# Performance work log

Measured on AMD Instinct MI355X. Metric: run time of the kernel, lower is better.

## Reference

```python
import math
import jax, jax.numpy as jnp
from jax import lax

D_MODEL = 4096
BATCH = 32
SEQ = 256
DEPTH = 2
DEC_BATCH = 4
DEC_SEQ = 1024

GRID_W = 64
N_MIXERS = 2
N_RWKV_LAYERS = (DEPTH + 1) // 2
N_GDN_LAYERS = DEPTH // 2
RWKV_HEAD = 64
RWKV_HEADS = D_MODEL // RWKV_HEAD
RWKV_LORA_W = 128
RWKV_LORA_A = 128
RWKV_GN_EPS = 64e-5
GDN_HEAD_K = 128
GDN_HEAD_V = 128
GDN_HEADS = D_MODEL // GDN_HEAD_V
GDN_CONV = 3
GDN_CHUNK = 64
NORM_EPS = 1e-6
L2_EPS = 1e-6


def rms_norm(x, w):
    xf = x.astype(jnp.float32)
    y = xf * lax.rsqrt(jnp.mean(xf * xf, axis=-1, keepdims=True) + NORM_EPS)
    return (y * w.astype(jnp.float32)).astype(x.dtype)


def l2_normalize(x):
    xf = x.astype(jnp.float32)
    return xf * lax.rsqrt(jnp.sum(xf * xf, axis=-1, keepdims=True) + L2_EPS)


def modulation(cond, w_ada, b_ada):
    m = jnp.matmul(jax.nn.silu(cond), w_ada) + b_ada
    shift, scale, gate = jnp.split(m[:, None, :], 3, axis=-1)
    return shift, scale, gate


def seq_shift(h):
    half = h.shape[-1] // 2
    prev = jnp.pad(h[:, :-1, :half], ((0, 0), (1, 0), (0, 0)))
    nxt = jnp.pad(h[:, 1:, half:], ((0, 0), (0, 1), (0, 0)))
    return jnp.concatenate([prev, nxt], axis=-1)


def grid_shift(h):
    B, T, D = h.shape
    rows = T // GRID_W
    g = h.reshape(B, rows, GRID_W, D)
    q = D // 4
    left = jnp.pad(g[:, :, :-1, :q], ((0, 0), (0, 0), (1, 0), (0, 0)))
    right = jnp.pad(g[:, :, 1:, q:2 * q], ((0, 0), (0, 0), (0, 1), (0, 0)))
    up = jnp.pad(g[:, :-1, :, 2 * q:3 * q], ((0, 0), (1, 0), (0, 0), (0, 0)))
    down = jnp.pad(g[:, 1:, :, 3 * q:], ((0, 0), (0, 1), (0, 0), (0, 0)))
    return jnp.concatenate([left, right, up, down], axis=-1).reshape(B, T, D)


def wkv7_scan(s_init, r, w, k, v, kk, b, reverse):
    def step(S, inp):
        r_t, w_t, k_t, v_t, kk_t, b_t = inp
        S = (S * w_t[:, :, None, :]
             - jnp.einsum('bhvk,bhk->bhv', S, kk_t)[..., None] * b_t[:, :, None, :]
             + v_t[..., None] * k_t[:, :, None, :])
        return S, jnp.einsum('bhvk,bhk->bhv', S, r_t)
    xs = tuple(jnp.swapaxes(t, 0, 1) for t in (r, w, k, v, kk, b))
    S, y = lax.scan(step, s_init, xs, reverse=reverse)
    return S, jnp.swapaxes(y, 0, 1)


def rwkv7_mix(h, h_shift, s0, mu, w_in, w0, w1, w2, a0, a1, a2, k_k, k_a, r_k, ln_w, ln_b, w_out):
    B, T, D = h.shape
    H, K = RWKV_HEADS, RWKV_HEAD
    f32 = jnp.float32
    heads = lambda t: t.astype(f32).reshape(t.shape[:-1] + (H, K))
    xx = h_shift - h
    x_rkvz = h[None] + xx[None] * mu[:4, None, None, :]
    r, k, v, z = jnp.einsum('pbtd,pde->pbte', x_rkvz, w_in)
    x_w = h + xx * mu[4]
    x_a = h + xx * mu[5]
    w_log = (w0[:, None, None, :] + jnp.einsum(
        'zbtl,zld->zbtd', jnp.tanh(jnp.einsum('btd,zdl->zbtl', x_w, w1)), w2)).astype(f32)
    decay = jnp.exp(-jnp.exp(-jax.nn.softplus(-w_log) - 0.5))
    iclr = jax.nn.sigmoid((a0[:, None, None, :] + jnp.einsum(
        'zbtl,zld->zbtd', jnp.einsum('btd,zdl->zbtl', x_a, a1), a2)).astype(f32))
    r_h, v_h, iclr_h, decay_h = heads(r), heads(v), heads(iclr), heads(decay)
    kk = l2_normalize(heads(k * k_k))
    k_dir = heads(k)[None] * (1.0 + (iclr_h - 1.0) * heads(k_a))
    b_dir = kk[None] * iclr_h
    s_f, y_f = wkv7_scan(s0[:, 0].astype(f32), r_h, decay_h[0], k_dir[0], v_h, kk, b_dir[0], False)
    s_b, y_b = wkv7_scan(s0[:, 1].astype(f32), r_h, decay_h[1], k_dir[1], v_h, kk, b_dir[1], True)
    y = y_f + y_b
    mean = jnp.mean(y, axis=-1, keepdims=True)
    var = jnp.mean(jnp.square(y - mean), axis=-1, keepdims=True)
    y = ((y - mean) * lax.rsqrt(var + RWKV_GN_EPS)).reshape(B, T, D) * ln_w.astype(f32) + ln_b.astype(f32)
    bonus = jnp.einsum('bthk,zbthk,zhk->bth', r_h, k_dir, r_k.astype(f32))
    y = y + (bonus[..., None] * v_h).reshape(B, T, D)
    out = jnp.matmul((y * jax.nn.silu(z.astype(f32))).astype(h.dtype), w_out)
    return out, s_f, s_b


def chunk_gated_delta(q, k, v, g, beta, s_init):
    B, T, H, DK = q.shape
    DV = v.shape[-1]
    C = GDN_CHUNK
    N = T // C

    def chunks(t):
        t = t.reshape((B, N, C, H) + t.shape[3:])
        return jnp.swapaxes(jnp.swapaxes(t, 0, 1), 2, 3)

    q, k, v, g, beta = (chunks(t) for t in (q, k, v, g, beta))
    gc = jnp.cumsum(g, axis=-1)
    tril = jnp.tril(jnp.ones((C, C), bool))
    strict = jnp.tril(jnp.ones((C, C), bool), -1)
    diff = gc[..., :, None] - gc[..., None, :]
    decay = jnp.where(tril, jnp.exp(jnp.where(tril, diff, 0.0)), 0.0)
    k_beta = k * beta[..., None]
    L = jnp.where(strict, jnp.einsum('nbhik,nbhjk->nbhij', k_beta, k) * decay, 0.0)
    eye = jnp.eye(C, dtype=jnp.float32)
    rhs = jnp.concatenate([v * beta[..., None], k_beta * jnp.exp(gc)[..., None]], axis=-1)
    sol = lax.linalg.triangular_solve(eye + L, rhs, left_side=True, lower=True, unit_diagonal=True)
    u, w = sol[..., :DV], sol[..., DV:]
    qk = jnp.where(tril, jnp.einsum('nbhik,nbhjk->nbhij', q, k) * decay, 0.0)

    def step(S, inp):
        q_c, k_c, u_c, w_c, qk_c, gc_c = inp
        v_new = u_c - jnp.einsum('bhck,bhkv->bhcv', w_c, S)
        o = (jnp.einsum('bhck,bhkv->bhcv', q_c * jnp.exp(gc_c)[..., None], S)
             + jnp.einsum('bhij,bhjv->bhiv', qk_c, v_new))
        g_last = gc_c[..., -1:]
        S = (S * jnp.exp(g_last)[..., None]
             + jnp.einsum('bhck,bhcv->bhkv', k_c * jnp.exp(g_last - gc_c)[..., None], v_new))
        return S, o

    S, o = lax.scan(step, s_init, (q, k, u, w, qk, gc))
    o = jnp.swapaxes(jnp.swapaxes(o, 2, 3), 0, 1).reshape(B, T, H, DV)
    return S, o


def centred_conv(x, w):
    pad = GDN_CONV // 2
    T = x.shape[1]
    xp = jnp.pad(x, ((0, 0), (pad, pad), (0, 0)))
    return sum(xp[:, j:j + T] * w[j] for j in range(GDN_CONV))


def gdn_mix(h, s0, w_in, conv_w, w_ab, A_log, dt_bias, norm_w, w_out):
    B, T, D = h.shape
    H, DK, DV = GDN_HEADS, GDN_HEAD_K, GDN_HEAD_V
    f32 = jnp.float32
    qkvz = jnp.matmul(h, w_in)
    n_qkv = 2 * H * DK + H * DV
    qkv = jax.nn.silu(centred_conv(qkvz[..., :n_qkv], conv_w))
    z = qkvz[..., n_qkv:]
    q = l2_normalize(qkv[..., :H * DK].reshape(B, T, H, DK)) * (DK ** -0.5)
    k = l2_normalize(qkv[..., H * DK:2 * H * DK].reshape(B, T, H, DK))
    v = qkv[..., 2 * H * DK:].astype(f32).reshape(B, T, H, DV)
    ab = jnp.matmul(h, w_ab).astype(f32).reshape(B, T, 2, 2, H)
    g = -jnp.exp(A_log.astype(f32)) * jax.nn.softplus(ab[:, :, :, 0] + dt_bias.astype(f32))
    beta = jax.nn.sigmoid(ab[:, :, :, 1])
    s_f, o_f = chunk_gated_delta(q, k, v, g[:, :, 0], beta[:, :, 0], s0[:, 0].astype(f32))
    rev = lambda t: jnp.flip(t, axis=1)
    s_b, o_b = chunk_gated_delta(rev(q), rev(k), rev(v), rev(g[:, :, 1]), rev(beta[:, :, 1]),
                                 s0[:, 1].astype(f32))
    o = o_f + rev(o_b)
    o = o * lax.rsqrt(jnp.mean(o * o, axis=-1, keepdims=True) + NORM_EPS) * norm_w.astype(f32)
    o = o.reshape(B, T, H * DV) * jax.nn.silu(z.astype(f32))
    return jnp.matmul(o.astype(h.dtype), w_out), s_f, s_b


def setup_inputs(seed: int = 0) -> dict:
    key = jax.random.key(seed)
    ks = iter(jax.random.split(key, 48))

    def nrm(shape, scale):
        return jax.random.normal(next(ks), shape, jnp.float32) * scale

    def unif(shape, lo, hi):
        return jax.random.uniform(next(ks), shape, jnp.float32, lo, hi)

    D = D_MODEL
    NA, NB = N_RWKV_LAYERS, N_GDN_LAYERS
    Hr, Kr = RWKV_HEADS, RWKV_HEAD
    Hg, DK, DV = GDN_HEADS, GDN_HEAD_K, GDN_HEAD_V
    s_in = D ** -0.5
    decay_speed = -6.5 + 5.0 * (jnp.arange(D, dtype=jnp.float32) / (D - 1)) ** 0.85
    dt = jnp.exp(unif((NB, 2, Hg), math.log(1e-3), math.log(1e-1)))
    dt_bias = dt + jnp.log(-jnp.expm1(-dt))
    a_log = jnp.log(unif((NB, 2, Hg), 1.0, 16.0))
    return {
        'x_prompt': nrm((BATCH, SEQ, D), 1.0),
        'x_sample': nrm((DEC_BATCH, DEC_SEQ, D), 1.0),
        'state_rwkv': nrm((DEC_BATCH, NA, 2, Hr, Kr, Kr), 0.5),
        'state_gdn': nrm((DEC_BATCH, NB, 2, Hg, DK, DV), 0.3),
        'c': nrm((DEC_BATCH, D), 1.0),
        'c_ctx': nrm((D,), 1.0),
        'ada_w': nrm((DEPTH, D, 3 * D), 0.5 * s_in),
        'ada_b': nrm((DEPTH, 3 * D), 0.02),
        'norm_w': 1.0 + nrm((DEPTH, D), 0.05),
        'final_norm_w': 1.0 + nrm((D,), 0.05),
        'rwkv_mu': unif((NA, 6, D), 0.0, 1.0),
        'rwkv_w_in': nrm((NA, 4, D, D), s_in),
        'rwkv_w0': decay_speed + nrm((NA, 2, D), 0.1),
        'rwkv_w1': nrm((NA, 2, D, RWKV_LORA_W), s_in),
        'rwkv_w2': nrm((NA, 2, RWKV_LORA_W, D), 0.1 * RWKV_LORA_W ** -0.5),
        'rwkv_a0': nrm((NA, 2, D), 0.1),
        'rwkv_a1': nrm((NA, 2, D, RWKV_LORA_A), s_in),
        'rwkv_a2': nrm((NA, 2, RWKV_LORA_A, D), 0.1 * RWKV_LORA_A ** -0.5),
        'rwkv_k_k': 0.85 + nrm((NA, D), 0.02),
        'rwkv_k_a': 1.0 + nrm((NA, D), 0.02),
        'rwkv_r_k': nrm((NA, 2, Hr, Kr), 0.1),
        'rwkv_ln_w': 1.0 + nrm((NA, D), 0.05),
        'rwkv_ln_b': nrm((NA, D), 0.02),
        'rwkv_w_out': nrm((NA, D, D), s_in),
        'gdn_w_in': nrm((NB, D, 2 * Hg * DK + 2 * Hg * DV), s_in),
        'gdn_conv': nrm((NB, GDN_CONV, 2 * Hg * DK + Hg * DV), 0.5),
        'gdn_w_ab': nrm((NB, D, 4 * Hg), s_in),
        'gdn_A_log': a_log,
        'gdn_dt_bias': dt_bias,
        'gdn_norm_w': 1.0 + nrm((NB, DV), 0.05),
        'gdn_w_out': nrm((NB, Hg * DV, D), s_in),
    }


def reference(x_prompt, x_sample, state_rwkv, state_gdn, c, c_ctx, ada_w, ada_b, norm_w, final_norm_w,
              rwkv_mu, rwkv_w_in, rwkv_w0, rwkv_w1, rwkv_w2, rwkv_a0, rwkv_a1, rwkv_a2, rwkv_k_k, rwkv_k_a,
              rwkv_r_k, rwkv_ln_w, rwkv_ln_b, rwkv_w_out,
              gdn_w_in, gdn_conv, gdn_w_ab, gdn_A_log, gdn_dt_bias, gdn_norm_w, gdn_w_out):
    n_ctx = x_prompt.shape[0]
    xp, xs = x_prompt, x_sample
    new_rwkv, new_gdn = [], []
    for i in range(DEPTH):
        j = i // N_MIXERS
        sh_p, sc_p, gt_p = modulation(c_ctx[None, :], ada_w[i], ada_b[i])
        sh_s, sc_s, gt_s = modulation(c, ada_w[i], ada_b[i])
# ... rest of the reference not shown
```

## Files before the change

### kernel.hip

```cpp
#include <hip/hip_runtime.h>
#include <cstdio>
#include <cstdint>
namespace pg8 {
#define PG8_LAS __attribute__((address_space(3)))
typedef unsigned short bf16_t;
typedef short bf16x8 __attribute__((ext_vector_type(8)));
typedef float f32x4 __attribute__((ext_vector_type(4)));
typedef unsigned u32x4 __attribute__((ext_vector_type(4)));
constexpr int BM = 256, BK = 64, HALF = 128, HTB = HALF * BK * 2  , STAGE_BYTES = 8 * HTB, NXCD = 8, WGM = 8;

__host__ __device__ __forceinline__ int lds_byte(int r, int c) { const int st = (r >> 4) * 2 + (c >> 5), rr = r & 15, cc = c & 31, ob = rr * 64 + cc * 2; return st * 1024 + (ob ^ (((ob >> 9) & 1) << 5)); }
__host__ __device__ __forceinline__ void stage_rc(int b, int& R, int& C) { const int st = b / 1024, sb = b % 1024, swz = sb ^ (((sb >> 9) & 1) << 5); R = (st >> 1) * 16 + swz / 64; C = (st & 1) * 32 + (swz % 64) / 2; }
__host__ __device__ __forceinline__ int perm32(int rho) { const int n = rho >> 4, i = rho & 15; return 8 * (i >> 2) + 4 * n + (i & 3); }

struct Unit { int pm, pn, k0, nt; };
struct Gemm { const bf16_t* A; const bf16_t* Bt; int M, N, K; };

__device__ __forceinline__ unsigned cvt_pk_bf16(float lo, float hi) { unsigned r; asm volatile("v_cvt_pk_bf16_f32 %0, %1, %2" : "=v"(r) : "v"(lo), "v"(hi)); return r; }

template <class Epi, class Sched, bool ALIGN_EPI = false, bool SP2 = false>
__device__ __forceinline__ void gemm_phase(PG8_LAS unsigned char* lds, const Gemm g, const Sched& S, const Epi& E) {
    const int tid = threadIdx.x, wid = __builtin_amdgcn_readfirstlane(tid >> 6), lane = tid & 63, wr = wid >> 2, wc = wid & 3, fr = lane & 15, fq = lane >> 4;
    const int K = g.K;
    unsigned voffA[2], voffB[2];
// ... 344 lines not shown
    }
    asm volatile("" ::: "memory");
    {
        f32x16 p[3];
#pragma unroll
        for (int t = 0; t < 3; ++t) p[t] = ltri_tile(NI, N2I, t, lane);
#pragma unroll
        for (int t = 0; t < 3; ++t)
#pragma unroll
            for (int r = 0; r < 16; ++r) sacc[t][r] -= p[t][r];
    }
    asm volatile("" ::: "memory");
#pragma unroll
    for (int t = 0; t < 3; ++t) ltri_store1(SI, t, sacc[t], lane);
    asm volatile("" ::: "memory");
}


__device__ __forceinline__ void inv_stepA(LAS unsigned char* LF, LAS unsigned char* DD, int lane) {
    const int b = lane >> 4;
    unsigned lfa = (unsigned)(size_t)LF + (unsigned)b * (16u * 272u + 64u); asm volatile("" : "+v"(lfa));
    LAS unsigned char* lf = (LAS unsigned char*)(size_t)lfa;
    int c_o = lane & 15; asm volatile("" : "+v"(c_o));
    float Td[16];
#pragma unroll
    for (int i = 0; i < 16; ++i) {
        float a0 = (c_o == i) ? 1.f : 0.f, a1 = 0.f, a2 = 0.f, a3 = 0.f;
#pragma unroll
        for (int j4 = 0; j4 < (i + 3) / 4; ++j4) { const f32x4 l = *(const LAS f32x4*)(lf + i * 272 + j4 * 16);
            if (4 * j4 + 0 < i) a0 -= l.x * Td[4 * j4 + 0]; if (4 * j4 + 1 < i) a1 -= l.y * Td[4 * j4 + 1]; if (4 * j4 + 2 < i) a2 -= l.z * Td[4 * j4 + 2]; if (4 * j4 + 3 < i) a3 -= l.w * Td[4 * j4 + 3]; }
        Td[i] = (a0 + a1) + (a2 + a3);
    }
    asm volatile("" ::: "memory");
    LAS unsigned char* dd = DD + lane * 2 + b * (16 * 144);
#pragma unroll
    for (int ii = 0; ii < 16; ++ii) *(LAS bf16*)(dd + ii * 144) = (bf16)(cvtpk(Td[ii], 0.f) & 0xffffu);
}
__device__ __forceinline__ void inv_zero_offdiag(LAS unsigned char* DD, int w, int lane) {
    const int bi = lane >> 4, bj = (bi + w) & 3; LAS unsigned char* p = DD + lane * 144 + bj * 32;
    *(LAS v4u*)p = (v4u){0u, 0u, 0u, 0u}; *(LAS v4u*)(p + 16) = (v4u){0u, 0u, 0u, 0u};
}
__device__ __forceinline__ f32x16 ltri_tile_rt(LAS unsigned char* X, LAS unsigned char* Y, int t, int lane) {
    f32x16 acc = zero16();
    const int mb = t ? 32 : 0, nb = (t == 2) ? 32 : 0;
    if (t != 2) {
#pragma unroll
        for (int ks = 0; ks < 2; ++ks) acc = MFMA32(frag_tr(Y, 144, 16 * ks, nb, lane), frag_row(X, 144, mb, ks, lane), acc);
    }
    if (t != 0) {
#pragma unroll
        for (int ks = 2; ks < 4; ++ks) acc = MFMA32(frag_tr(Y, 144, 16 * ks, nb, lane), frag_row(X, 144, mb, ks, lane), acc);
    }
    return acc;
}

namespace rk {
constexpr int P = 144, IMG = 64 * P;
constexpr int O_KKD = 0, O_RD = IMG, O_BI = 2 * IMG, O_KI = 3 * IMG, O_KET = 4 * IMG, O_BET = 5 * IMG, O_VT = 6 * IMG  , O_AKK = 7 * IMG, O_UT = 7 * IMG  ,
              O_ARB = 8 * IMG, O_ARK = 9 * IMG, O_T = 10 * IMG, O_XT = 11 * IMG, O_HT = 12 * IMG, O_LF = 13 * IMG, PLF = 272, O_GAM = O_LF + 64 * PLF, O_WTOT = O_GAM + 256, O_END = O_WTOT + 2048;
static_assert(O_END <= 143360, "rwkv chunk LDS map");
}
struct RkStep { int row0, T, h, d, n, nch; const float* sinit; float* sfin; };
__device__ __forceinline__ bool rk_unit(int u, RkStep& s, const float* state_rwkv, float* RS) {
    if (u >= 4608) return false;
    if (u < 512) { const int bl = u >> 7, rem = u & 127; s.h = rem >> 1; s.d = rem & 1; s.row0 = MC + bl * 1024; s.T = 1024; s.nch = 16; s.sinit = state_rwkv + ((size_t)(bl * 2 + s.d) * 64 + s.h) * 4096; s.sfin = nullptr; }
    else { const int ct = u - 512, b = ct >> 7, rem = ct & 127; s.h = rem >> 1; s.d = rem & 1; s.row0 = b * 256; s.T = 256; s.nch = 4; s.sinit = nullptr; s.sfin = RS + ((size_t)(b * 2 + s.d) * 64 + s.h) * 4096; }
    s.n = 0; return true;
}
__device__ __forceinline__ int rk_row(const RkStep& s, int tau) { const int tt = s.n * 64 + tau; return s.row0 + (s.d ? (s.T - 1 - tt) : tt); }

__device__ __forceinline__ void rwkv_chunk_phase(LAS unsigned char* lds, int tid, int lane, int wave, int bx, int G, const bf16* RKVZ, const bf16* LWIC, const float* k_k, const float* k_a,
                                                 const float* state_rwkv, float* RS, bf16* YF, bf16* YB,
                                                 const float* gw_in, const float* gw_ab, const float* gw_out, bf16* WIN1, bf16* GOUT1) {
    using namespace rk;
    RkStep st;
    int u = bx;
    bool have = rk_unit(u, st, state_rwkv, RS);
    v4u qr, qk, qv, qw, qi; qr = qk = qv = qw = qi = (v4u){0u, 0u, 0u, 0u};
    if (have) { const size_t o = (size_t)rk_row(st, 8 * wave + (lane >> 3)) * D + st.h * 64 + (lane & 7) * 8;
        qr = *(const v4u*)(RKVZ + o); qk = *(const v4u*)(RKVZ + (size_t)M * D + o); qv = *(const v4u*)(RKVZ + (size_t)2 * M * D + o); qw = *(const v4u*)(LWIC + (size_t)st.d * M * D + o); qi = *(const v4u*)(LWIC + (size_t)(2 + st.d) * M * D + o); }
    f32x16 hacc = zero16();
    const int tb = (wave & 3) >> 1, vb = wave & 1;
    const int lane_in = lane; float kkc = 0.f, kac = 0.f;
    float tv[32]; bf16* tdst = nullptr; bool tpend = false; int tslot = 0;
#define TR_ITEMS 161
#define TR_FINISH() do { if (tpend) { _Pragma("unroll") for (int k_ = 0; k_ < 32; ++k_) asm volatile("" : "+v"(tv[k_])); \
        _Pragma("unroll") for (int q_ = 0; q_ < 4; ++q_) { v4u w_; w_.x = cvtpk(tv[8 * q_], tv[8 * q_ + 1]); w_.y = cvtpk(tv[8 * q_ + 2], tv[8 * q_ + 3]); w_.z = cvtpk(tv[8 * q_ + 4], tv[8 * q_ + 5]); w_.w = cvtpk(tv[8 * q_ + 6], tv[8 * q_ + 7]); *(v4u*)(tdst + 8 * q_) = w_; } \
        tpend = false; } } while (0)
#define TR_START() do { const int slot_ = tslot * 2 + (wave >> 2); ++tslot; if (slot_ < TR_ITEMS) { const int item_ = bx * TR_ITEMS + slot_, nb_ = item_ >> 7, k0_ = (item_ & 127) * 32; const float* src_; int ns_; \
        if (nb_ < 256) { src_ = gw_in + (size_t)k0_ * 16384 + nb_ * 64 + lane_in; ns_ = 16384; tdst = WIN1 + (size_t)(nb_ * 64 + lane_in) * 4096 + k0_; } \
        else if (nb_ < 258) { src_ = gw_ab + (size_t)k0_ * 128 + (nb_ - 256) * 64 + lane_in; ns_ = 128; tdst = WIN1 + (size_t)(16384 + (nb_ - 256) * 64 + lane_in) * 4096 + k0_; } \
        else { src_ = gw_out + (size_t)k0_ * 4096 + (nb_ - 258) * 64 + lane_in; ns_ = 4096; tdst = GOUT1 + (size_t)((nb_ - 258) * 64 + lane_in) * 4096 + k0_; } \
        _Pragma("unroll") for (int k_ = 0; k_ < 32; ++k_) tv[k_] = __builtin_nontemporal_load(src_ + (size_t)k_ * ns_); tpend = true; } } while (0)
    while (have) {
        int lane = lane_in; asm volatile("" : "+v"(lane));
        const int hh = lane >> 5, l31 = lane & 31;
        if (st.n == 0) { const int c = st.h * 64 + lane; kkc = k_k[c]; kac = k_a[c]; }
        if (st.n == 0 && wave >= 4) {
            if (st.sinit) {
#pragma unroll
                for (int g = 0; g < 4; ++g) { const f32x4 v = *(const f32x4*)(st.sinit + (size_t)(vb * 32 + l31) * 64 + tb * 32 + 8 * g + 4 * hh); hacc[4 * g] = v.x; hacc[4 * g + 1] = v.y; hacc[4 * g + 2] = v.z; hacc[4 * g + 3] = v.w; }
            } else hacc = zero16();
            store_tile_T(lds + O_HT, P, vb * 32, tb * 32, hacc, lane);
        }
        float fr[8], fk[8], fw[8], fi[8];
        {
            asm volatile("" : "+v"(qr), "+v"(qk), "+v"(qv), "+v"(qw), "+v"(qi));
            const int ro = (8 * wave + (lane >> 3)) * P + (lane & 7) * 16;
            *(LAS v4u*)(lds + O_RD + ro) = qr; *(LAS v4u*)(lds + O_KKD + ro) = qk; *(LAS v4u*)(lds + O_BI + ro) = qw; *(LAS v4u*)(lds + O_KI + ro) = qi; *(LAS v4u*)(lds + O_VT + ro) = qv;
#pragma unroll
            for (int i = 0; i < 8; ++i) { const int a = (8 * wave + i) * P + lane * 2;
                fr[i] = bf2f(*(const LAS bf16*)(lds + O_RD + a)); fk[i] = bf2f(*(const LAS bf16*)(lds + O_KKD + a)); fw[i] = bf2f(*(const LAS bf16*)(lds + O_BI + a)); fi[i] = bf2f(*(const LAS bf16*)(lds + O_KI + a)); }
            asm volatile("" ::: "memory");
        }
        float gl[8]; { float run = 0.f;
#pragma unroll
            for (int i = 0; i < 8; ++i) { run += fw[i]; gl[i] = run; } }
        ((LAS float*)(lds + O_WTOT))[wave * 64 + lane] = gl[7];
        LDS_BAR();
        float prefix = 0.f, gtot = 0.f;
#pragma unroll
        for (int w2 = 0; w2 < 8; ++w2) { const float t = ((LAS float*)(lds + O_WTOT))[w2 * 64 + lane]; if (w2 < wave) prefix += t; gtot += t; }
        {
            float ket[8], bet[8];
            float eprev = __expf(prefix);
            const float egt = __expf(gtot); if (wave == 0) ((LAS float*)(lds + O_GAM))[lane] = egt;
#pragma unroll
            for (int i = 0; i < 8; ++i) {
                const float Gi = prefix + gl[i];
                const float kkv = fk[i] * kkc; const float nrm = wave_sum_dpp(kkv * kkv); const float kk = kkv * rsqrtf(nrm + 1e-6f);
                const float bb = kk * fi[i], kt = fk[i] * (1.f + (fi[i] - 1.f) * kac);
                const float eG = __expf(Gi), enG = __builtin_amdgcn_rcpf(eG), eC = egt * enG;
                const int tau = 8 * wave + i;
                *(LAS bf16*)(lds + O_KKD + tau * P + lane * 2) = (bf16)cvtpk(kk * eprev, 0.f);
                *(LAS bf16*)(lds + O_RD + tau * P + lane * 2) = (bf16)cvtpk(fr[i] * eG, 0.f);
                *(LAS bf16*)(lds + O_BI + tau * P + lane * 2) = (bf16)cvtpk(bb * enG, 0.f);
                *(LAS bf16*)(lds + O_KI + tau * P + lane * 2) = (bf16)cvtpk(kt * enG, 0.f);
                ket[i] = kt * eC; bet[i] = -bb * eC; eprev = eG;
            }
            v4u w;
            w.x = cvtpk(ket[0], ket[1]); w.y = cvtpk(ket[2], ket[3]); w.z = cvtpk(ket[4], ket[5]); w.w = cvtpk(ket[6], ket[7]); *(LAS v4u*)(lds + O_KET + lane * P + 16 * wave) = w;
            w.x = cvtpk(bet[0], bet[1]); w.y = cvtpk(bet[2], bet[3]); w.z = cvtpk(bet[4], bet[5]); w.w = cvtpk(bet[6], bet[7]); *(LAS v4u*)(lds + O_BET + lane * P + 16 * wave) = w;
        }
        LDS_BAR();
        RkStep nx = st; bool nhave = true; int nu = u;
        if (st.n + 1 < st.nch) nx.n = st.n + 1; else { nu = u + G; nhave = rk_unit(nu, nx, state_rwkv, RS); }
        if (nhave) { const size_t o = (size_t)rk_row(nx, 8 * wave + (lane >> 3)) * D + nx.h * 64 + (lane & 7) * 8;
            qr = *(const v4u*)(RKVZ + o); qk = *(const v4u*)(RKVZ + (size_t)M * D + o); qv = *(const v4u*)(RKVZ + (size_t)2 * M * D + o); qw = *(const v4u*)(LWIC + (size_t)nx.d * M * D + o); qi = *(const v4u*)(LWIC + (size_t)(2 + nx.d) * M * D + o); }
#define RK_TILE(mat_, kind_) do { const int mat = (mat_), sb = ((kind_) == 1) ? 1 : 0, tbb = ((kind_) == 0) ? 0 : 1; \
            LAS unsigned char* srcS = lds + ((mat & 1) ? O_KI : O_BI); LAS unsigned char* srcT = lds + ((mat & 2) ? O_RD : O_KKD); \
            f32x16 acc = zero16(); \
            _Pragma("unroll") for (int ks = 0; ks < 4; ++ks) acc = MFMA32(frag_row(srcS, P, sb * 32, ks, lane), frag_row(srcT, P, tbb * 32, ks, lane), acc); \
            const int t = tbb * 32 + l31; \
            LAS unsigned char* dst = lds + (mat == 0 ? O_T   : (mat == 1 ? O_AKK : (mat == 2 ? O_ARB : O_ARK))); \
            if (sb == tbb) {                                                \
                const int dlt = l31 - 4 * hh; \
                _Pragma("unroll") for (int i = 0; i < 16; ++i) { const int ci = (i & 3) + 8 * (i >> 2); const bool keep = (mat < 2) ? (ci < dlt) : (ci <= dlt); acc[i] = keep ? (mat == 2 ? -acc[i] : acc[i]) : 0.f; } \
                if (mat == 0) {                                             \
                    _Pragma("unroll") for (int g = 0; g < 4; ++g) *(LAS f32x4*)(lds + O_LF + t * PLF + (sb * 32 + 8 * g + 4 * hh) * 4) = (f32x4){acc[4 * g], acc[4 * g + 1], acc[4 * g + 2], acc[4 * g + 3]}; \
                    _Pragma("unroll") for (int i = 0; i < 16; ++i) { const int ci = (i & 3) + 8 * (i >> 2) + 4 * hh; if ((ci >> 4) == (l31 >> 4)) acc[i] = 0.f; } \
                } \
            } else if (mat == 2) { _Pragma("unroll") for (int i = 0; i < 16; ++i) acc[i] = -acc[i]; } \
            store_tile_T(dst, P, tbb * 32, sb * 32, acc, lane); } while (0)
        RK_TILE((wave < 3) ? 0 : (wave < 6 ? 2 : 1), (wave < 6) ? (wave % 3) : (wave - 6));
        LDS_BAR();
        f32x16 yacc = zero16(), isacc = zero16();
        if (wave == 3) inv_stepA(lds + O_LF, lds + O_BI, lane);
        asm volatile("" ::: "memory");
#define RK_XTILE() do { \
            f32x16 acc = zero16(); \
_Pragma("unroll") \
            for (int ks = 0; ks < 4; ++ks) { if (ks < 2 * (tb + 1)) acc = MFMA32(frag_row(lds + O_AKK, P, tb * 32, ks, lane), frag_tr(lds + O_VT, P, 16 * ks, vb * 32, lane), acc); } \
_Pragma("unroll") \
            for (int ks = 0; ks < 4; ++ks) acc = MFMA32(frag_row(lds + O_KKD, P, tb * 32, ks, lane), frag_row(lds + O_HT, P, vb * 32, ks, lane), acc); \
            store_tile_T(lds + O_XT, P, vb * 32, tb * 32, acc, lane); } while (0)
        if (wave >= 4) RK_TILE((wave == 4) ? 1 : 3, (wave == 4) ? 2 : (wave - 5));
#define RK_YPART() do { \
            _Pragma("unroll") for (int ks = 0; ks < 4; ++ks) yacc = MFMA32(frag_row(lds + O_HT, P, vb * 32, ks, lane), frag_row(lds + O_RD, P, tb * 32, ks, lane), yacc); } while (0)
        if (wave < 3) { inv_zero_offdiag(lds + O_BI, wave + 1, lane); RK_YPART(); }
        LDS_BAR();
        if (wave == 3) RK_YPART();
        if (wave >= 4) RK_XTILE();
        if ((wave & 3) == 3) { TR_FINISH(); TR_START(); }
        if (wave < 3) { const f32x16 p_ = ltri_tile_rt(lds + O_BI, lds + O_T, wave, lane); ltri_store1(lds + O_KI, wave, p_, lane);
#pragma unroll
            for (int r = 0; r < 16; ++r) isacc[r] = ((wave != 1 && l31 == crow(r, hh)) ? 1.f : 0.f) - p_[r]; }
        LDS_BAR();
        if (wave < 3) { const f32x16 p_ = ltri_tile_rt(lds + O_KI, lds + O_KI, wave, lane); ltri_store1(lds + O_LF, wave, p_, lane);
#pragma unroll
            for (int r = 0; r < 16; ++r) isacc[r] += p_[r]; }
        LDS_BAR();
        if (wave < 3) { const f32x16 p_ = ltri_tile_rt(lds + O_KI, lds + O_LF, wave, lane);
#pragma unroll
            for (int r = 0; r < 16; ++r) isacc[r] -= p_[r];
            ltri_store1(lds + O_T, wave, isacc, lane); }
        LDS_BAR();
        if (wave < 3) { const f32x16 p_ = ltri_tile_rt(lds + O_T, lds + O_BI, wave, lane); ltri_store1(lds + O_KI, wave, p_, lane); }
#undef RK_YPART
#undef RK_XTILE
#undef RK_TILE
        LDS_BAR();
        if (wave >= 4) {
            f32x16 acc = zero16();
#pragma unroll
            for (int ks = 0; ks < 4; ++ks) { if (ks < 2 * (tb + 1)) acc = MFMA32(frag_row(lds + O_KI, P, tb * 32, ks, lane), frag_row(lds + O_XT, P, vb * 32, ks, lane), acc); }
            store_tile_T(lds + O_UT, P, vb * 32, tb * 32, acc, lane);
        }
        LDS_BAR();
        if (wave < 4) {
#pragma unroll
            for (int ks = 0; ks < 4; ++ks) { if (ks < 2 * (tb + 1)) { yacc = MFMA32(frag_tr(lds + O_VT, P, 16 * ks, vb * 32, lane), frag_row(lds + O_ARK, P, tb * 32, ks, lane), yacc);
                                                                      yacc = MFMA32(frag_row(lds + O_UT, P, vb * 32, ks, lane), frag_row(lds + O_ARB, P, tb * 32, ks, lane), yacc); } }
            bf16* Yd = (st.d ? YB : YF) + (size_t)rk_row(st, tb * 32 + l31) * D + st.h * 64 + vb * 32 + 4 * hh;
#pragma unroll
// ... 50 lines not shown
    }
    f32x16 sacc[2]; sacc[0] = zero16(); sacc[1] = zero16();
    const int ib = wave >> 2, vb = wave & 3;
    const int db = wave >> 1, vb2 = 2 * (wave & 1);
    while (have) {
        int lane = lane_in; asm volatile("" : "+v"(lane));
        const int hh = lane >> 5, l31 = lane & 31;
        if (st.n == 0) {
#pragma unroll
            for (int t = 0; t < 2; ++t) {
                if (st.sinit) {
#pragma unroll
                    for (int r = 0; r < 16; ++r) sacc[t][r] = st.sinit[(size_t)(db * 32 + crow(r, hh)) * 128 + (vb2 + t) * 32 + l31];
                } else sacc[t] = zero16();
                store_tile_T(lds + O_ST, P128, (vb2 + t) * 32, db * 32, sacc[t], lane);
            }
        }
#pragma unroll
        for (int e = 0; e < 2; ++e) { const int p = tid + 512 * e, r = p >> 4, ch = p & 15;
            *(LAS v4u*)(lds + O_Q + r * P128 + ch * 16) = pq[e]; *(LAS v4u*)(lds + O_K + r * P128 + ch * 16) = pkk[e]; *(LAS v4u*)(lds + O_V + r * P128 + ch * 16) = pvv[e]; }
        if (wave == 0) {
            const float x = wave_incl_scan_dpp(pg);
            const float glast = __builtin_bit_cast(float, __builtin_amdgcn_readlane(__builtin_bit_cast(int, x), 63));
            ((LAS float*)(lds + V_GC))[lane] = x; ((LAS float*)(lds + V_BETA))[lane] = pb; ((LAS float*)(lds + V_EGC))[lane] = __expf(x); ((LAS float*)(lds + V_ELAST))[lane] = __expf(glast - x);
            if (lane == 0) ((LAS float*)(lds + V_EGL))[0] = __expf(glast);
        }
        LDS_BAR();
        GdStep nx = st; bool nhave = true; int nu = u;
        if (st.n + 1 < st.nch) nx.n = st.n + 1; else { nu = u + G; nhave = gd_unit(nu, nx, state_gdn, GS); }
        if (nhave) {
#pragma unroll
            for (int e = 0; e < 2; ++e) { const int p = tid + 512 * e, r = p >> 4, ch = p & 15; const bf16* src = QKVc + (size_t)gd_row(nx, r) * 12288 + nx.h * 128 + ch * 8;
                pq[e] = *(const v4u*)src; pkk[e] = *(const v4u*)(src + 4096); pvv[e] = *(const v4u*)(src + 8192); }
            if (wave == 0) { const size_t o = (size_t)gd_row(nx, lane) * 128 + nx.d * 64 + nx.h; pg = GB[o]; pb = GB[o + 32]; }
        }
        {
            const int mat = wave >> 2, ib2 = (wave >> 1) & 1, jb = wave & 1;
            if (jb <= ib2) {
                f32x16 acc = zero16();
#pragma unroll
                for (int ks = 0; ks < 8; ++ks) acc = MFMA32(frag_row(lds + O_K, P128, jb * 32, ks, lane), frag_row(lds + (mat ? O_Q : O_K), P128, ib2 * 32, ks, lane), acc);
                const int i = ib2 * 32 + l31; const float gi = ((LAS float*)(lds + V_GC))[i]; const float bi = mat ? 1.f : ((LAS float*)(lds + V_BETA))[i];
                const bool diag = (jb == ib2);
#pragma unroll
                for (int g = 0; g < 4; ++g) { const f32x4 gj = *(const LAS f32x4*)(lds + V_GC + (jb * 32 + 8 * g + 4 * hh) * 4);
#pragma unroll
                    for (int e = 0; e < 4; ++e) { const int j = jb * 32 + 8 * g + 4 * hh + e; const bool keep = !diag || (mat ? (j <= i) : (j < i));
                        const float ex = __expf(fminf(gi - gj[e], 0.f)); acc[4 * g + e] = keep ? acc[4 * g + e] * ex * bi : 0.f; } }
                if (mat == 0) {
                    if (diag) {
#pragma unroll
                        for (int g = 0; g < 4; ++g) *(LAS f32x4*)(lds + O_LF + i * PLF + (jb * 32 + 8 * g + 4 * hh) * 4) = (f32x4){acc[4 * g], acc[4 * g + 1], acc[4 * g + 2], acc[4 * g + 3]};
#pragma unroll
                        for (int r = 0; r < 16; ++r) { const int j = jb * 32 + crow(r, hh); if ((j >> 4) == (i >> 4)) acc[r] = 0.f; }
                    }
                    store_tile_T(lds + O_LOFF, P64, ib2 * 32, jb * 32, acc, lane);
                } else store_tile_T(lds + O_QK, P64, ib2 * 32, jb * 32, acc, lane);
            }
        }
        LDS_BAR();
        if (wave == 3) inv_stepA(lds + O_LF, lds + O_DD, lane);
        asm volatile("" ::: "memory");
        f32x16 oacc = zero16(), isacc = zero16();
#define GD_QS() do { \
        _Pragma("unroll") for (int ks = 0; ks < 8; ++ks) oacc = MFMA32(frag_row(lds + O_ST, P128, vb * 32, ks, lane), frag_row(lds + O_Q, P128, ib * 32, ks, lane), oacc); \
        { const float eg = ((LAS float*)(lds + V_EGC))[ib * 32 + l31]; _Pragma("unroll") for (int r = 0; r < 16; ++r) oacc[r] *= eg; } } while (0)
        if (wave < 3) inv_zero_offdiag(lds + O_DD, wave + 1, lane);
        if (wave != 3) GD_QS();
        LDS_BAR();
        if (wave == 3) GD_QS();
        if (wave < 3) { const f32x16 p_ = ltri_tile_rt(lds + O_DD, lds + O_LOFF, wave, lane); ltri_store1(lds + O_NI, wave, p_, lane);
// ... 58 lines not shown
                for (int t = 0; t < 2; ++t)
#pragma unroll
                    for (int r = 0; r < 16; ++r) st.sfin[(size_t)(db * 32 + crow(r, hh)) * 128 + (vb2 + t) * 32 + l31] = sacc[t][r];
            }
        }
        LDS_BAR();
        st = nx; have = nhave; u = nu;
    }
}

struct MultiOrder {
    int G, c;
    int nA, nNA, pmStrideA, pnStrideA;
    int nB, pmBaseB, pnBaseB;
    int ntFull, ksplit;
    __device__ __forceinline__ bool next(int i, pg8::Unit& u) const {
        const int L = i * G + c; const int perA = NPAN * nNA, totA = nA * perA, perB = NPAN * ksplit;
        if (L >= totA + nB * perB) return false;
        int pm, pn, k0 = 0, nt = ntFull;
        if (L < totA) {
            const int g = L / perA; int wgid = L - g * perA;
            if (G == 256) {
                const int ii = wgid >> 8, cc = wgid & 255, xcd = cc & 7, j = cc >> 3, s = ii * 8 + xcd, ncb = nNA >> 2, grp = s / ncb, cb = s - grp * ncb;
                pm = g * pmStrideA + (NPAN / 8 - 1 - grp) * 8 + (j & 7);
                pn = g * pnStrideA + cb * 4 + (j >> 3);
            } else {
            { const int nwg = perA, q = nwg / 8, r = nwg % 8, xcd = wgid % 8, off = wgid / 8; wgid = (xcd < r ? xcd * (q + 1) : r * (q + 1) + (xcd - r) * q) + off; }
            const int nig = 8 * nNA, gid = wgid / nig, fm = gid * 8, gsz = (NPAN - fm) < 8 ? (NPAN - fm) : 8;
            pm = g * pmStrideA + fm + ((wgid % nig) % gsz); pn = g * pnStrideA + (wgid % nig) / gsz;
            }
        } else {
            const int l = L - totA; const int gB = l / perB, rem = l - gB * perB, pmm = rem / ksplit, kq = rem - pmm * ksplit;
            pm = pmBaseB + gB * NPAN + pmm; pn = pnBaseB + gB; nt = ntFull / ksplit; k0 = kq * nt * 64;
        }
        u = pg8::Unit{pm, pn, k0, nt}; return true;
    }
    __device__ __forceinline__ void a_ready(const pg8::Unit&) const {}
    __device__ __forceinline__ void done(const pg8::Unit&) const {}
};

typedef pg8::f32x4 A4;
__device__ __forceinline__ float red8(float v) { v += __shfl_xor(v, 1); v += __shfl_xor(v, 2); v += __shfl_xor(v, 4); return v; }
__device__ __forceinline__ void bf8(v4u w, f32x4& lo, f32x4& hi) { v2u a; a.x = w.x; a.y = w.y; lo = bf4(a); a.x = w.z; a.y = w.w; hi = bf4(a); }
__device__ __forceinline__ v4u pk8(f32x4 lo, f32x4 hi) { v4u r; r.x = pk2(lo.x, lo.y); r.y = pk2(lo.z, lo.w); r.z = pk2(hi.x, hi.y); r.w = pk2(hi.z, hi.w); return r; }
struct EpiP2 {
    static constexpr bool PERM = true, AFTER_DRAIN = false;
    bf16* RKVZ; bf16* MID;
    __device__ __forceinline__ void operator()(const A4 (&acc)[2][2][4][2], const pg8::Unit& u, int wr, int wc, int fr, int fq) const {
// ... 8 lines not shown
                        w.x = pg8::cvt_pk_bf16(v0[0], v0[1]); w.y = pg8::cvt_pk_bf16(v0[2], v0[3]); w.z = pg8::cvt_pk_bf16(v1[0], v1[1]); w.w = pg8::cvt_pk_bf16(v1[2], v1[3]);
                        __builtin_nontemporal_store(w, (v4u*)(rowp + bj * 128)); } }
        } else {
            const int g2 = u.pn - 64;
            const int row0 = (u.pm - (4 + g2) * NPAN) * 256 + wr * 64 + fr, col0 = wc * 32 + 8 * fq;
#pragma unroll
            for (int ai = 0; ai < 2; ++ai)
#pragma unroll
                for (int m = 0; m < 4; ++m)
#pragma unroll
                    for (int bj = 0; bj < 2; ++bj) { A4 v0 = acc[ai][bj][m][0], v1 = acc[ai][bj][m][1];
                        if (g2 == 0) { for (int e = 0; e < 4; ++e) { v0[e] = 1.f - 2.f * __builtin_amdgcn_rcpf(1.f + __expf(2.f * v0[e])); v1[e] = 1.f - 2.f * __builtin_amdgcn_rcpf(1.f + __expf(2.f * v1[e])); } }
                        v4u w; w.x = pg8::cvt_pk_bf16(v0[0], v0[1]); w.y = pg8::cvt_pk_bf16(v0[2], v0[3]); w.z = pg8::cvt_pk_bf16(v1[0], v1[1]); w.w = pg8::cvt_pk_bf16(v1[2], v1[3]);
                        *(v4u*)(MID + ((size_t)(g2 * 2 + bj) * M + row0 + ai * 128 + m * 16) * 128 + col0) = w; }
        }
    }
};
struct EpiP3 {
    static constexpr bool PERM = true, AFTER_DRAIN = false;
    bf16* LWIC; const float* w0; const float* a0;
    __device__ __forceinline__ void operator()(const A4 (&acc)[2][2][4][2], const pg8::Unit& u, int wr, int wc, int fr, int fq) const {
        const int gi = u.pn >> 4;
        const int row0 = u.pm * 256 + wr * 64 + fr, col0 = (u.pn & 15) * 256 + wc * 32 + 8 * fq;
        const float* bias = (gi < 2 ? w0 + gi * D : a0 + (gi - 2) * D) + col0; const float osc = gi < 2 ? -0.6065306597126334f : 1.f;
        A4 bv[2][2];
#pragma unroll
        for (int bj = 0; bj < 2; ++bj)
#pragma unroll
            for (int n = 0; n < 2; ++n) bv[bj][n] = *(const A4*)(bias + bj * 128 + 4 * n);
#pragma unroll
        for (int ai = 0; ai < 2; ++ai)
#pragma unroll
            for (int m = 0; m < 4; ++m) { bf16* rowp = LWIC + (size_t)(row0 + ai * 128 + m * 16) * D + col0;
#pragma unroll
                for (int bj = 0; bj < 2; ++bj) { A4 v0 = acc[ai][bj][m][0] + bv[bj][0], v1 = acc[ai][bj][m][1] + bv[bj][1];
                    for (int e = 0; e < 4; ++e) { v0[e] = osc * sigmoidf_(v0[e]); v1[e] = osc * sigmoidf_(v1[e]); }
                    v4u w; w.x = pg8::cvt_pk_bf16(v0[0], v0[1]); w.y = pg8::cvt_pk_bf16(v0[2], v0[3]); w.z = pg8::cvt_pk_bf16(v1[0], v1[1]); w.w = pg8::cvt_pk_bf16(v1[2], v1[3]);
                    *(v4u*)(rowp + bj * 128) = w; asm volatile("" ::: "memory"); }
                }
    }
};
template <bool SRC_BF16, bool OUT_BF16>
struct EpiRes {
    static constexpr bool PERM = true, AFTER_DRAIN = false;
    const void* srcC; const void* srcL;
    void* out; const float* mod;
    __device__ __forceinline__ void operator()(const A4 (&acc)[2][2][4][2], const pg8::Unit& u, int wr, int wc, int fr, int fq) const {
// ... 239 lines not shown
        for (int b = 0; b < 6; ++b) {
            v4u nx[8];
#pragma unroll
            for (int k = 0; k < 8; ++k) { const int j = 8 * b + 10 + k; nx[k] = (v4u){0u, 0u, 0u, 0u}; if (b < 5 && m0 - 1 + j < M) nx[k] = *(const v4u*)(base + (size_t)j * 16384); }
#pragma unroll
            for (int r = 0; r < 8; ++r) {
                const int m = m0 + 8 * b + r; int t, T; if (m < MC) { t = m & 255; T = 256; } else { t = (m - MC) & 1023; T = 1024; }
                f32x4 x1a, x1b, x0a, x0b, x2a, x2b; bf8(w[r + 1], x1a, x1b); bf8(w[r], x0a, x0b); bf8(w[r + 2], x2a, x2b);
                if (t == 0) { x0a = (f32x4){0.f, 0.f, 0.f, 0.f}; x0b = x0a; }
                if (t == T - 1) { x2a = (f32x4){0.f, 0.f, 0.f, 0.f}; x2b = x2a; }
                f32x4 ya = silu4(w0a * x0a + w1a * x1a + w2a * x2a), yb = silu4(w0b * x0b + w1b * x1b + w2b * x2b);
                if (it < 16) { const float ss = red16(sum4(ya * ya) + sum4(yb * yb)); const float scl = rsqrtf(ss + 1e-6f) * qs; ya = ya * scl; yb = yb * scl; }
                *(v4u*)(QKVc + (size_t)m * 12288 + c) = pk8(ya, yb);
            }
            w[0] = w[8]; w[1] = w[9];
#pragma unroll
            for (int k = 0; k < 8; ++k) w[2 + k] = nx[k];
        }
    }
    for (int m = gw; m < M; m += NGW) {
        const int dir = lane >> 5, hh = lane & 31; float a = 0.f, b = 0.f;
#pragma unroll
        for (int kq = 0; kq < 4; ++kq) { a += AB[((size_t)kq * M + m) * 128 + dir * 64 + hh]; b += AB[((size_t)kq * M + m) * 128 + dir * 64 + 32 + hh]; }
        GB[(size_t)m * 128 + dir * 64 + hh] = -__expf(A_log[dir * 32 + hh]) * softplusf_(a + dt_bias[dir * 32 + hh]);
        GB[(size_t)m * 128 + dir * 64 + 32 + hh] = sigmoidf_(b);
    }
}
__device__ __forceinline__ void gdn_seq(LAS float* wl, int lane, int row0, int T, int h, int d, int hv, const bf16* QKVc, const float* GB, const float* sinit, float* sfin, float* Od) {
    float S[128];
    const int vc = hv * 64 + lane;
    if (sinit) {
#pragma unroll
        for (int k = 0; k < 128; ++k) S[k] = sinit[k * 128 + vc];
    } else {
#pragma unroll
        for (int k = 0; k < 128; ++k) S[k] = 0.f;
    }
#pragma unroll 1
    for (int t0 = 0; t0 < T; t0 += 8) {
#pragma unroll
        for (int i = 0; i < 8; ++i) {
            const int tt = t0 + i, t = d ? (T - 1 - tt) : tt; const size_t row = (size_t)(row0 + t);
            const unsigned q2 = *(const unsigned*)(QKVc + row * 12288 + h * 128 + lane * 2), k2 = *(const unsigned*)(QKVc + row * 12288 + 4096 + h * 128 + lane * 2);
            const float vf = bf2f(QKVc[row * 12288 + 8192 + h * 128 + vc]);
            LAS float* p = wl + i * 384;
            p[2 * lane] = __builtin_bit_cast(float, q2 << 16); p[2 * lane + 1] = __builtin_bit_cast(float, q2 & 0xffff0000u);
            p[128 + 2 * lane] = __builtin_bit_cast(float, k2 << 16); p[128 + 2 * lane + 1] = __builtin_bit_cast(float, k2 & 0xffff0000u);
            p[256 + lane] = vf;
            if (lane == 0) { p[320] = __expf(GB[row * 128 + d * 64 + h]); p[321] = GB[row * 128 + d * 64 + 32 + h]; }
        }
        LDS_WAIT();
#pragma unroll 1
        for (int i = 0; i < 8; ++i) {
            const LAS f32x4* Q4 = (const LAS f32x4*)(wl + i * 384); const LAS f32x4* K4 = Q4 + 32;
            const float vv = wl[i * 384 + 256 + lane], a = wl[i * 384 + 320], beta = wl[i * 384 + 321];
            float d0 = 0.f, d1 = 0.f, d2 = 0.f, d3 = 0.f;
#pragma unroll
            for (int k4 = 0; k4 < 32; ++k4) { const f32x4 q = K4[k4]; d0 += S[4 * k4] * q.x; d1 += S[4 * k4 + 1] * q.y; d2 += S[4 * k4 + 2] * q.z; d3 += S[4 * k4 + 3] * q.w;
                if ((k4 & 7) == 7) asm volatile("" ::: "memory"); }
            const float dot = (d0 + d1) + (d2 + d3);
            const float cc = beta * (vv - a * dot);
            float y0 = 0.f, y1 = 0.f, y2 = 0.f, y3 = 0.f;
#pragma unroll
            for (int k4 = 0; k4 < 32; ++k4) { const f32x4 kq = K4[k4], qq = Q4[k4];
                float s;
                s = a * S[4 * k4] + cc * kq.x; S[4 * k4] = s; y0 += s * qq.x;
                s = a * S[4 * k4 + 1] + cc * kq.y; S[4 * k4 + 1] = s; y1 += s * qq.y;
                s = a * S[4 * k4 + 2] + cc * kq.z; S[4 * k4 + 2] = s; y2 += s * qq.z;
                s = a * S[4 * k4 + 3] + cc * kq.w; S[4 * k4 + 3] = s; y3 += s * qq.w;
                if ((k4 & 3) == 3) asm volatile("" ::: "memory"); }
            const int tt = t0 + i, t = d ? (T - 1 - tt) : tt;
            Od[(size_t)(row0 + t) * D + h * 128 + vc] = (y0 + y1) + (y2 + y3);
// ... 235 lines not shown
```

Before: 5.582 ms.

## Switch decays to base-2 exponentials and micro-optimise RWKV and GDN chunk kernels

Log-decay values are pre-scaled by log2(e), both in the RWKV bias constant and the GDN gate, so the scan kernels can call the hardware exp2 directly instead of __expf. The RWKV key L2-norm is now computed per token from the packed loads with DPP reductions and broadcast through readlane, replacing a per-element wave reduction. The diff also packs bf16 LDS stores in pairs, uses float2 vector math in the triangular inverse, splits the diagonal and off-diagonal decay masking in the GDN chunk kernel, moves weight-transpose interleaving points, and changes the GEMM tile panel order. These changes can shift rounding slightly, and the altered tile order may change cache locality.

```diff
diff --git a/kernel.hip b/kernel.hip
--- a/kernel.hip
+++ b/kernel.hip
@@ -390,19 +390,23 @@
     unsigned lfa = (unsigned)(size_t)LF + (unsigned)b * (16u * 272u + 64u); asm volatile("" : "+v"(lfa));
     LAS unsigned char* lf = (LAS unsigned char*)(size_t)lfa;
     int c_o = lane & 15; asm volatile("" : "+v"(c_o));
-    float Td[16];
+    typedef float f32x2v __attribute__((ext_vector_type(2)));
+    f32x2v T2[8];
+#pragma unroll
+    for (int k = 0; k < 8; ++k) T2[k] = (f32x2v){0.f, 0.f};
 #pragma unroll
     for (int i = 0; i < 16; ++i) {
-        float a0 = (c_o == i) ? 1.f : 0.f, a1 = 0.f, a2 = 0.f, a3 = 0.f;
+        f32x2v a = (f32x2v){(c_o == i) ? 1.f : 0.f, 0.f}, a2 = (f32x2v){0.f, 0.f};
 #pragma unroll
         for (int j4 = 0; j4 < (i + 3) / 4; ++j4) { const f32x4 l = *(const LAS f32x4*)(lf + i * 272 + j4 * 16);
-            if (4 * j4 + 0 < i) a0 -= l.x * Td[4 * j4 + 0]; if (4 * j4 + 1 < i) a1 -= l.y * Td[4 * j4 + 1]; if (4 * j4 + 2 < i) a2 -= l.z * Td[4 * j4 + 2]; if (4 * j4 + 3 < i) a3 -= l.w * Td[4 * j4 + 3]; }
-        Td[i] = (a0 + a1) + (a2 + a3);
+            a -= (f32x2v){l.x, l.y} * T2[2 * j4]; a2 -= (f32x2v){l.z, l.w} * T2[2 * j4 + 1]; }
+        const float t = (a.x + a.y) + (a2.x + a2.y);
+        if (i & 1) T2[i >> 1].y = t; else T2[i >> 1].x = t;
     }
     asm volatile("" ::: "memory");
     LAS unsigned char* dd = DD + lane * 2 + b * (16 * 144);
 #pragma unroll
-    for (int ii = 0; ii < 16; ++ii) *(LAS bf16*)(dd + ii * 144) = (bf16)(cvtpk(Td[ii], 0.f) & 0xffffu);
+    for (int ii = 0; ii < 16; ii += 2) { const unsigned w = cvtpk(T2[ii >> 1].x, T2[ii >> 1].y); *(LAS bf16*)(dd + ii * 144) = (bf16)w; *(LAS bf16*)(dd + (ii + 1) * 144) = (bf16)(w >> 16); }
 }
 __device__ __forceinline__ void inv_zero_offdiag(LAS unsigned char* DD, int w, int lane) {
     const int bi = lane >> 4, bj = (bi + w) & 3; LAS unsigned char* p = DD + lane * 144 + bj * 32;
@@ -449,7 +453,7 @@
         qr = *(const v4u*)(RKVZ + o); qk = *(const v4u*)(RKVZ + (size_t)M * D + o); qv = *(const v4u*)(RKVZ + (size_t)2 * M * D + o); qw = *(const v4u*)(LWIC + (size_t)st.d * M * D + o); qi = *(const v4u*)(LWIC + (size_t)(2 + st.d) * M * D + o); }
     f32x16 hacc = zero16();
     const int tb = (wave & 3) >> 1, vb = wave & 1;
-    const int lane_in = lane; float kkc = 0.f, kac = 0.f;
+    const int lane_in = lane; float kkc = 0.f, kac = 0.f; f32x4 kk8a = (f32x4){0.f, 0.f, 0.f, 0.f}, kk8b = kk8a;
     float tv[32]; bf16* tdst = nullptr; bool tpend = false; int tslot = 0;
 #define TR_ITEMS 161
 #define TR_FINISH() do { if (tpend) { _Pragma("unroll") for (int k_ = 0; k_ < 32; ++k_) asm volatile("" : "+v"(tv[k_])); \
@@ -463,7 +467,7 @@
     while (have) {
         int lane = lane_in; asm volatile("" : "+v"(lane));
         const int hh = lane >> 5, l31 = lane & 31;
-        if (st.n == 0) { const int c = st.h * 64 + lane; kkc = k_k[c]; kac = k_a[c]; }
+        if (st.n == 0) { const int c = st.h * 64 + lane; kkc = k_k[c]; kac = k_a[c]; const float* kp = k_k + st.h * 64 + (lane & 7) * 8; kk8a = *(const f32x4*)kp; kk8b = *(const f32x4*)(kp + 4); }
         if (st.n == 0 && wave >= 4) {
             if (st.sinit) {
 #pragma unroll
@@ -471,9 +475,17 @@
             } else hacc = zero16();
             store_tile_T(lds + O_HT, P, vb * 32, tb * 32, hacc, lane);
         }
-        float fr[8], fk[8], fw[8], fi[8];
+        float fr[8], fk[8], fw[8], fi[8]; float nrm_tok;
         {
             asm volatile("" : "+v"(qr), "+v"(qk), "+v"(qv), "+v"(qw), "+v"(qi));
+            {
+                v2u h0; h0.x = qk.x; h0.y = qk.y; v2u h1; h1.x = qk.z; h1.y = qk.w;
+                const f32x4 ka = bf4(h0) * kk8a, kb = bf4(h1) * kk8b; const f32x4 q_ = ka * ka + kb * kb; float s_ = (q_.x + q_.y) + (q_.z + q_.w);
+#define DPPF_(x, ctrl) __builtin_bit_cast(float, __builtin_amdgcn_update_dpp(0, __builtin_bit_cast(int, (x)), (ctrl), 0xf, 0xf, false))
+                s_ += DPPF_(s_, 0xB1); s_ += DPPF_(s_, 0x4E); s_ += DPPF_(s_, 0x141);
+#undef DPPF_
+                nrm_tok = s_;
+            }
             const int ro = (8 * wave + (lane >> 3)) * P + (lane & 7) * 16;
             *(LAS v4u*)(lds + O_RD + ro) = qr; *(LAS v4u*)(lds + O_KKD + ro) = qk; *(LAS v4u*)(lds + O_BI + ro) = qw; *(LAS v4u*)(lds + O_KI + ro) = qi; *(LAS v4u*)(lds + O_VT + ro) = qv;
 #pragma unroll
@@ -491,20 +503,25 @@
         for (int w2 = 0; w2 < 8; ++w2) { const float t = ((LAS float*)(lds + O_WTOT))[w2 * 64 + lane]; if (w2 < wave) prefix += t; gtot += t; }
         {
             float ket[8], bet[8];
-            float eprev = __expf(prefix);
-            const float egt = __expf(gtot); if (wave == 0) ((LAS float*)(lds + O_GAM))[lane] = egt;
+            float eprev = __builtin_amdgcn_exp2f(prefix);
+            const float egt = __builtin_amdgcn_exp2f(gtot); if (wave == 0) ((LAS float*)(lds + O_GAM))[lane] = egt;
+            float pKK[8], pR[8], pB[8], pK[8];
 #pragma unroll
             for (int i = 0; i < 8; ++i) {
                 const float Gi = prefix + gl[i];
-                const float kkv = fk[i] * kkc; const float nrm = wave_sum_dpp(kkv * kkv); const float kk = kkv * rsqrtf(nrm + 1e-6f);
+                const float kkv = fk[i] * kkc; const float nrm = __builtin_bit_cast(float, __builtin_amdgcn_readlane(__builtin_bit_cast(int, nrm_tok), 8 * i)); const float kk = kkv * __builtin_amdgcn_rsqf(nrm + 1e-6f);
                 const float bb = kk * fi[i], kt = fk[i] * (1.f + (fi[i] - 1.f) * kac);
-                const float eG = __expf(Gi), enG = __builtin_amdgcn_rcpf(eG), eC = egt * enG;
-                const int tau = 8 * wave + i;
-                *(LAS bf16*)(lds + O_KKD + tau * P + lane * 2) = (bf16)cvtpk(kk * eprev, 0.f);
-                *(LAS bf16*)(lds + O_RD + tau * P + lane * 2) = (bf16)cvtpk(fr[i] * eG, 0.f);
-                *(LAS bf16*)(lds + O_BI + tau * P + lane * 2) = (bf16)cvtpk(bb * enG, 0.f);
-                *(LAS bf16*)(lds + O_KI + tau * P + lane * 2) = (bf16)cvtpk(kt * enG, 0.f);
+                const float eG = __builtin_amdgcn_exp2f(Gi), enG = __builtin_amdgcn_rcpf(eG), eC = egt * enG;
+                pKK[i] = kk * eprev; pR[i] = fr[i] * eG; pB[i] = bb * enG; pK[i] = kt * enG;
                 ket[i] = kt * eC; bet[i] = -bb * eC; eprev = eG;
+            }
+#pragma unroll
+            for (int i = 0; i < 8; i += 2) {
+                LAS unsigned char* o = lds + (8 * wave + i) * P + lane * 2; unsigned w2;
+                w2 = cvtpk(pKK[i], pKK[i + 1]); *(LAS bf16*)(o + O_KKD) = (bf16)w2; *(LAS bf16*)(o + O_KKD + P) = (bf16)(w2 >> 16);
+                w2 = cvtpk(pR[i], pR[i + 1]);   *(LAS bf16*)(o + O_RD) = (bf16)w2;  *(LAS bf16*)(o + O_RD + P) = (bf16)(w2 >> 16);
+                w2 = cvtpk(pB[i], pB[i + 1]);   *(LAS bf16*)(o + O_BI) = (bf16)w2;  *(LAS bf16*)(o + O_BI + P) = (bf16)(w2 >> 16);
+                w2 = cvtpk(pK[i], pK[i + 1]);   *(LAS bf16*)(o + O_KI) = (bf16)w2;  *(LAS bf16*)(o + O_KI + P) = (bf16)(w2 >> 16);
             }
             v4u w;
             w.x = cvtpk(ket[0], ket[1]); w.y = cvtpk(ket[2], ket[3]); w.z = cvtpk(ket[4], ket[5]); w.w = cvtpk(ket[6], ket[7]); *(LAS v4u*)(lds + O_KET + lane * P + 16 * wave) = w;
@@ -549,15 +566,16 @@
         LDS_BAR();
         if (wave == 3) RK_YPART();
         if (wave >= 4) RK_XTILE();
-        if ((wave & 3) == 3) { TR_FINISH(); TR_START(); }
         if (wave < 3) { const f32x16 p_ = ltri_tile_rt(lds + O_BI, lds + O_T, wave, lane); ltri_store1(lds + O_KI, wave, p_, lane);
 #pragma unroll
             for (int r = 0; r < 16; ++r) isacc[r] = ((wave != 1 && l31 == crow(r, hh)) ? 1.f : 0.f) - p_[r]; }
         LDS_BAR();
+        if ((wave & 3) == 3) TR_FINISH();
         if (wave < 3) { const f32x16 p_ = ltri_tile_rt(lds + O_KI, lds + O_KI, wave, lane); ltri_store1(lds + O_LF, wave, p_, lane);
 #pragma unroll
             for (int r = 0; r < 16; ++r) isacc[r] += p_[r]; }
         LDS_BAR();
+        if ((wave & 3) == 3) TR_START();
         if (wave < 3) { const f32x16 p_ = ltri_tile_rt(lds + O_KI, lds + O_LF, wave, lane);
 #pragma unroll
             for (int r = 0; r < 16; ++r) isacc[r] -= p_[r];
@@ -654,8 +672,8 @@
         if (wave == 0) {
             const float x = wave_incl_scan_dpp(pg);
             const float glast = __builtin_bit_cast(float, __builtin_amdgcn_readlane(__builtin_bit_cast(int, x), 63));
-            ((LAS float*)(lds + V_GC))[lane] = x; ((LAS float*)(lds + V_BETA))[lane] = pb; ((LAS float*)(lds + V_EGC))[lane] = __expf(x); ((LAS float*)(lds + V_ELAST))[lane] = __expf(glast - x);
-            if (lane == 0) ((LAS float*)(lds + V_EGL))[0] = __expf(glast);
+            ((LAS float*)(lds + V_GC))[lane] = x; ((LAS float*)(lds + V_BETA))[lane] = pb; ((LAS float*)(lds + V_EGC))[lane] = __builtin_amdgcn_exp2f(x); ((LAS float*)(lds + V_ELAST))[lane] = __builtin_amdgcn_exp2f(glast - x);
+            if (lane == 0) ((LAS float*)(lds + V_EGL))[0] = __builtin_amdgcn_exp2f(glast);
         }
         LDS_BAR();
         GdStep nx = st; bool nhave = true; int nu = u;
@@ -674,11 +692,18 @@
                 for (int ks = 0; ks < 8; ++ks) acc = MFMA32(frag_row(lds + O_K, P128, jb * 32, ks, lane), frag_row(lds + (mat ? O_Q : O_K), P128, ib2 * 32, ks, lane), acc);
                 const int i = ib2 * 32 + l31; const float gi = ((LAS float*)(lds + V_GC))[i]; const float bi = mat ? 1.f : ((LAS float*)(lds + V_BETA))[i];
                 const bool diag = (jb == ib2);
-#pragma unroll
-                for (int g = 0; g < 4; ++g) { const f32x4 gj = *(const LAS f32x4*)(lds + V_GC + (jb * 32 + 8 * g + 4 * hh) * 4);
-#pragma unroll
-                    for (int e = 0; e < 4; ++e) { const int j = jb * 32 + 8 * g + 4 * hh + e; const bool keep = !diag || (mat ? (j <= i) : (j < i));
-                        const float ex = __expf(fminf(gi - gj[e], 0.f)); acc[4 * g + e] = keep ? acc[4 * g + e] * ex * bi : 0.f; } }
+                if (diag) {
+#pragma unroll
+                    for (int g = 0; g < 4; ++g) { const f32x4 gj = *(const LAS f32x4*)(lds + V_GC + (jb * 32 + 8 * g + 4 * hh) * 4);
+#pragma unroll
+                        for (int e = 0; e < 4; ++e) { const int j = jb * 32 + 8 * g + 4 * hh + e; const bool keep = mat ? (j <= i) : (j < i);
+                            const float ex = __builtin_amdgcn_exp2f(gi - gj[e]); acc[4 * g + e] = keep ? acc[4 * g + e] * (ex * bi) : 0.f; } }
+                } else {
+#pragma unroll
+                    for (int g = 0; g < 4; ++g) { const f32x4 gj = *(const LAS f32x4*)(lds + V_GC + (jb * 32 + 8 * g + 4 * hh) * 4);
+#pragma unroll
+                        for (int e = 0; e < 4; ++e) acc[4 * g + e] *= __builtin_amdgcn_exp2f(gi - gj[e]) * bi; }
+                }
                 if (mat == 0) {
                     if (diag) {
 #pragma unroll
@@ -783,8 +808,7 @@
             const int g = L / perA; int wgid = L - g * perA;
             if (G == 256) {
                 const int ii = wgid >> 8, cc = wgid & 255, xcd = cc & 7, j = cc >> 3, s = ii * 8 + xcd, ncb = nNA >> 2, grp = s / ncb, cb = s - grp * ncb;
-                pm = g * pmStrideA + (NPAN / 8 - 1 - grp) * 8 + (j & 7);
-                pn = g * pnStrideA + cb * 4 + (j >> 3);
+                pm = g * pmStrideA + grp * 8 + (j & 7); pn = g * pnStrideA + cb * 4 + (j >> 3);
             } else {
             { const int nwg = perA, q = nwg / 8, r = nwg % 8, xcd = wgid % 8, off = wgid / 8; wgid = (xcd < r ? xcd * (q + 1) : r * (q + 1) + (xcd - r) * q) + off; }
             const int nig = 8 * nNA, gid = wgid / nig, fm = gid * 8, gsz = (NPAN - fm) < 8 ? (NPAN - fm) : 8;
@@ -839,7 +863,7 @@
     __device__ __forceinline__ void operator()(const A4 (&acc)[2][2][4][2], const pg8::Unit& u, int wr, int wc, int fr, int fq) const {
         const int gi = u.pn >> 4;
         const int row0 = u.pm * 256 + wr * 64 + fr, col0 = (u.pn & 15) * 256 + wc * 32 + 8 * fq;
-        const float* bias = (gi < 2 ? w0 + gi * D : a0 + (gi - 2) * D) + col0; const float osc = gi < 2 ? -0.6065306597126334f : 1.f;
+        const float* bias = (gi < 2 ? w0 + gi * D : a0 + (gi - 2) * D) + col0; const float osc = gi < 2 ? -0.8750387749145276f : 1.f;
         A4 bv[2][2];
 #pragma unroll
         for (int bj = 0; bj < 2; ++bj)
@@ -1125,7 +1149,7 @@
         const int dir = lane >> 5, hh = lane & 31; float a = 0.f, b = 0.f;
 #pragma unroll
         for (int kq = 0; kq < 4; ++kq) { a += AB[((size_t)kq * M + m) * 128 + dir * 64 + hh]; b += AB[((size_t)kq * M + m) * 128 + dir * 64 + 32 + hh]; }
-        GB[(size_t)m * 128 + dir * 64 + hh] = -__expf(A_log[dir * 32 + hh]) * softplusf_(a + dt_bias[dir * 32 + hh]);
+        GB[(size_t)m * 128 + dir * 64 + hh] = -1.4426950408889634f * __expf(A_log[dir * 32 + hh]) * softplusf_(a + dt_bias[dir * 32 + hh]);
         GB[(size_t)m * 128 + dir * 64 + 32 + hh] = sigmoidf_(b);
     }
 }
@@ -1150,7 +1174,7 @@
             p[2 * lane] = __builtin_bit_cast(float, q2 << 16); p[2 * lane + 1] = __builtin_bit_cast(float, q2 & 0xffff0000u);
             p[128 + 2 * lane] = __builtin_bit_cast(float, k2 << 16); p[128 + 2 * lane + 1] = __builtin_bit_cast(float, k2 & 0xffff0000u);
             p[256 + lane] = vf;
-            if (lane == 0) { p[320] = __expf(GB[row * 128 + d * 64 + h]); p[321] = GB[row * 128 + d * 64 + 32 + h]; }
+            if (lane == 0) { p[320] = __builtin_amdgcn_exp2f(GB[row * 128 + d * 64 + h]); p[321] = GB[row * 128 + d * 64 + 32 + h]; }
         }
         LDS_WAIT();
 #pragma unroll 1
```

After: 5.463 ms (median of 2 runs). 1.02x faster.
